# Optimization experiments

Measured on AMD Instinct MI355X. Metric: run time of the kernel, lower is better.

The kernel has to match this reference:

```python
import math
import jax, jax.numpy as jnp
from jax import lax
import numpy as np

D_MODEL = 1024
BATCH = 8
SEQ = 8192
DEPTH = 2

PLE_DIM = 256
D_FF = 2816
DA_QK_DIM = 64
DA_V_DIM = 2 * DA_QK_DIM
DA_HEADS = (D_MODEL // 2) // DA_V_DIM
DA_WIDTH = DA_HEADS * DA_V_DIM
SSM_GROUP = 16
SSM_WIDTH = D_MODEL // 4
SSM_GROUPS = SSM_WIDTH // SSM_GROUP
SSM_STATE = 64
SA_HEAD_DIM = 64
SA_WIDTH = D_MODEL // 4
SA_HEADS = SA_WIDTH // SA_HEAD_DIM
IDX_HEADS = 8
IDX_DIM = 32
TOPK_MAX = 256
REL_BUCKETS = 32
REL_MAX_DIST = 128
N_ATT_HEADS = DA_HEADS + SA_HEADS
Q_BLOCK = 128
D_MIX = DA_WIDTH + SSM_WIDTH + SA_WIDTH
ALPHA = (2 * DEPTH) ** 0.25
BETA = (8 * DEPTH) ** -0.25
LN_EPS = 1e-5
IN_SIZES = (DA_HEADS * 2 * DA_QK_DIM, DA_HEADS * 2 * DA_QK_DIM, DA_HEADS * DA_V_DIM,
            SSM_WIDTH,
            SA_HEADS * SA_HEAD_DIM, SA_HEAD_DIM, SA_HEAD_DIM,
            IDX_HEADS * IDX_DIM, IDX_DIM, IDX_HEADS)
IN_COLS = sum(IN_SIZES)


def layer_norm(x, g, b):
    xf = x.astype(jnp.float32)
    mu = xf.mean(-1, keepdims=True)
    var = jnp.square(xf - mu).mean(-1, keepdims=True)
    return ((xf - mu) * lax.rsqrt(var + LN_EPS) * g + b).astype(x.dtype)


def rms_norm(x, g):
    xf = x.astype(jnp.float32)
    return (xf * lax.rsqrt(jnp.mean(xf * xf, -1, keepdims=True) + LN_EPS) * g).astype(x.dtype)


def swiglu(x, w_gate, w_up, w_down):
    return (jax.nn.silu(x @ w_gate) * (x @ w_up)) @ w_down


def t5_bucket(rel):
    n = jnp.maximum(rel, 0)
    max_exact = REL_BUCKETS // 2
    nf = jnp.maximum(n, 1).astype(jnp.float32)
    large = max_exact + (jnp.log(nf / max_exact) / math.log(REL_MAX_DIST / max_exact)
                         * (REL_BUCKETS - max_exact)).astype(jnp.int32)
    large = jnp.minimum(large, REL_BUCKETS - 1)
    return jnp.where(n < max_exact, n, large)


def diff_attention(q, k, v, lam, bias_table):
    bsz, L, H = q.shape[0], q.shape[1], q.shape[2]
    nb = L // Q_BLOCK
    scale = DA_QK_DIM ** -0.5
    key_pos = jnp.arange(L)
    q_blocks = q.reshape(bsz, nb, Q_BLOCK, H, 2, DA_QK_DIM).swapaxes(0, 1)

    def block(args):
        qb, start = args
        qpos = start + jnp.arange(Q_BLOCK)
        rel = qpos[:, None] - key_pos[None, :]
        bias = bias_table[t5_bucket(rel)].transpose(2, 0, 1).astype(jnp.float32)
        s = jnp.einsum('bqhcd,bshcd->bhcqs', qb, k).astype(jnp.float32) * scale + bias[None, :, None]
        s = jnp.where(rel >= 0, s, -jnp.inf)
        pr = jax.nn.softmax(s, axis=-1)
        a = (pr[:, :, 0] - lam * pr[:, :, 1]).astype(v.dtype)
        return jnp.einsum('bhqs,bshe->bqhe', a, v)

    o = lax.map(block, (q_blocks, jnp.arange(nb) * Q_BLOCK))
    return o.swapaxes(0, 1).reshape(bsz, L, H, DA_V_DIM)


def _ssm_combine(e1, e2):
    a1r, a1i, b1r, b1i = e1
    a2r, a2i, b2r, b2i = e2
    return (a2r * a1r - a2i * a1i, a2r * a1i + a2i * a1r,
            a2r * b1r - a2i * b1i + b2r, a2r * b1i + a2i * b1r + b2i)


def s5_ssm(u, lam_re, lam_im, log_dt, b_re, b_im, c_re, c_im, d_skip, w_glu):
    f32 = jnp.float32
    bsz, L, _ = u.shape
    ug = u.reshape(bsz, L, SSM_GROUPS, SSM_GROUP).astype(f32)
    dt = jnp.exp(log_dt.astype(f32))[:, None]
    lr, li = lam_re.astype(f32), lam_im.astype(f32)
    mag = jnp.exp(lr * dt)
    ab_re, ab_im = mag * jnp.cos(li * dt), mag * jnp.sin(li * dt)
    den = lr * lr + li * li
    nr, ni = ab_re - 1.0, ab_im
    f_re, f_im = (nr * lr + ni * li) / den, (ni * lr - nr * li) / den
    br, bi = b_re.astype(f32), b_im.astype(f32)
    bb_re = f_re[..., None] * br - f_im[..., None] * bi
    bb_im = f_re[..., None] * bi + f_im[..., None] * br
    bu_re = jnp.einsum('gpc,blgc->blgp', bb_re, ug)
    bu_im = jnp.einsum('gpc,blgc->blgp', bb_im, ug)
    a_re = jnp.broadcast_to(ab_re, bu_re.shape)
    a_im = jnp.broadcast_to(ab_im, bu_re.shape)
    _, _, x_re, x_im = lax.associative_scan(_ssm_combine, (a_re, a_im, bu_re, bu_im), axis=1)
    y = (jnp.einsum('gcp,blgp->blgc', c_re.astype(f32), x_re)
         - jnp.einsum('gcp,blgp->blgc', c_im.astype(f32), x_im))
    y = y + d_skip.astype(f32).reshape(SSM_GROUPS, SSM_GROUP) * ug
    y = jax.nn.gelu(y.reshape(bsz, L, SSM_WIDTH))
    y = y * jax.nn.sigmoid(y @ w_glu.astype(f32))
    return y.astype(u.dtype)


def dsa_attention(q, k, v, qi, ki, wi, bias_table):
    bsz, L = q.shape[0], q.shape[1]
    topk = min(TOPK_MAX, L // 4)
    nb = L // Q_BLOCK
    key_pos = jnp.arange(L)
    scale = SA_HEAD_DIM ** -0.5
    w_scale = IDX_HEADS ** -0.5 * IDX_DIM ** -0.5

    def to_blocks(a):
        return a.reshape(bsz, nb, Q_BLOCK, *a.shape[2:]).swapaxes(0, 1)

    def block(args):
        qb, qib, wib, start = args
        qpos = start + jnp.arange(Q_BLOCK)
        iscore = jax.nn.relu(jnp.einsum('bqhd,bsd->bqhs', qib, ki).astype(jnp.float32))
        iscore = jnp.einsum('bqhs,bqh->bqs', iscore, wib.astype(jnp.float32) * w_scale)
        iscore = jnp.where(key_pos[None, :] <= qpos[:, None], iscore, -jnp.inf)
        _, idx = lax.top_k(iscore, topk)
        k_sel = jax.vmap(lambda kk, ii: kk[ii])(k, idx)
        v_sel = jax.vmap(lambda vv, ii: vv[ii])(v, idx)
        rel = qpos[None, :, None] - idx
        bias = bias_table[t5_bucket(rel)].transpose(0, 3, 1, 2).astype(jnp.float32)
        s = jnp.einsum('bqhd,bqkd->bhqk', qb, k_sel).astype(jnp.float32) * scale + bias
        s = jnp.where((rel >= 0)[:, None], s, -jnp.inf)
        pr = jax.nn.softmax(s, axis=-1).astype(v.dtype)
        return jnp.einsum('bhqk,bqkd->bqhd', pr, v_sel)

    o = lax.map(block, (to_blocks(q), to_blocks(qi), to_blocks(wi), jnp.arange(nb) * Q_BLOCK))
    return o.swapaxes(0, 1).reshape(bsz, L, SA_WIDTH)


def hybrid_mixer(x, w_in, w_o, lam_q1, lam_k1, lam_q2, lam_k2, lam_init, subln_g,
                 ssm_lam_re, ssm_lam_im, ssm_log_dt, ssm_b_re, ssm_b_im, ssm_c_re, ssm_c_im,
                 ssm_d, ssm_w_glu, rel_bias):
    bsz, L, _ = x.shape
    h = x @ w_in
    offsets = [int(o) for o in np.cumsum(IN_SIZES)[:-1]]
    da_q, da_k, da_v, ssm_u, sa_q, sa_k, sa_v, ix_q, ix_k, ix_w = jnp.split(h, offsets, axis=-1)
    lam = (jnp.exp(jnp.sum(lam_q1.astype(jnp.float32) * lam_k1))
           - jnp.exp(jnp.sum(lam_q2.astype(jnp.float32) * lam_k2)) + lam_init)
    o_da = diff_attention(da_q.reshape(bsz, L, DA_HEADS, 2, DA_QK_DIM),
                          da_k.reshape(bsz, L, DA_HEADS, 2, DA_QK_DIM),
                          da_v.reshape(bsz, L, DA_HEADS, DA_V_DIM),
                          lam, rel_bias[:, :DA_HEADS])
    o_da = (rms_norm(o_da, subln_g) * (1.0 - lam_init)).reshape(bsz, L, DA_WIDTH)
    o_ssm = s5_ssm(ssm_u, ssm_lam_re, ssm_lam_im, ssm_log_dt, ssm_b_re, ssm_b_im,
                   ssm_c_re, ssm_c_im, ssm_d, ssm_w_glu)
    o_sa = dsa_attention(sa_q.reshape(bsz, L, SA_HEADS, SA_HEAD_DIM), sa_k, sa_v,
                         ix_q.reshape(bsz, L, IDX_HEADS, IDX_DIM), ix_k, ix_w,
                         rel_bias[:, DA_HEADS:])
    return jnp.concatenate([o_da, o_ssm, o_sa], axis=-1) @ w_o


def setup_inputs(seed: int = 0) -> dict:
    key = jax.random.key(seed)
    ks = iter(jax.random.split(key, 40))
    f32 = jnp.float32

    def nrm(shape, scale):
        return jax.random.normal(next(ks), shape, f32) * scale

    def gain(shape):
        return 1.0 + nrm(shape, 0.02)

    N = DEPTH
    n_idx = jnp.arange(SSM_STATE, dtype=f32)
    log_dt = jax.random.uniform(next(ks), (N, SSM_GROUPS), f32, math.log(1e-3), math.log(1e-1))
    return {
        'x': nrm((BATCH, SEQ, D_MODEL), 1.0),
        'p': nrm((DEPTH, BATCH, SEQ, PLE_DIM), 1.0),
        'rel_bias': nrm((REL_BUCKETS, N_ATT_HEADS), 0.5),
        'ffn1_w_gate': nrm((N, D_MODEL, D_FF), D_MODEL ** -0.5),
        'ffn1_w_up': nrm((N, D_MODEL, D_FF), D_MODEL ** -0.5),
        'ffn1_w_down': nrm((N, D_FF, D_MODEL), D_FF ** -0.5 * BETA),
        'ln1_g': gain((N, D_MODEL)),
        'ln1_b': nrm((N, D_MODEL), 0.02),
        'w_in': nrm((N, D_MODEL, IN_COLS), D_MODEL ** -0.5),
        'w_o': nrm((N, D_MIX, D_MODEL), D_MIX ** -0.5 * BETA),
        'da_lam_q1': nrm((N, DA_QK_DIM), 0.1),
        'da_lam_k1': nrm((N, DA_QK_DIM), 0.1),
        'da_lam_q2': nrm((N, DA_QK_DIM), 0.1),
        'da_lam_k2': nrm((N, DA_QK_DIM), 0.1),
        'da_subln_g': gain((N, DA_V_DIM)),
        'ssm_lam_re': -0.5 + nrm((N, SSM_GROUPS, SSM_STATE), 0.01),
        'ssm_lam_im': jnp.pi * n_idx + nrm((N, SSM_GROUPS, SSM_STATE), 0.01),
        'ssm_log_dt': log_dt,
        'ssm_b_re': nrm((N, SSM_GROUPS, SSM_STATE, SSM_GROUP), (2.0 * SSM_GROUP) ** -0.5),
        'ssm_b_im': nrm((N, SSM_GROUPS, SSM_STATE, SSM_GROUP), (2.0 * SSM_GROUP) ** -0.5),
        'ssm_c_re': nrm((N, SSM_GROUPS, SSM_GROUP, SSM_STATE), SSM_STATE ** -0.5),
        'ssm_c_im': nrm((N, SSM_GROUPS, SSM_GROUP, SSM_STATE), SSM_STATE ** -0.5),
        'ssm_d': nrm((N, SSM_WIDTH), 1.0),
        'ssm_w_glu': nrm((N, SSM_WIDTH, SSM_WIDTH), SSM_WIDTH ** -0.5),
        'ln2_g': gain((N, D_MODEL)),
        'ln2_b': nrm((N, D_MODEL), 0.02),
# ... rest of the reference not shown
```

## Files before the change

### kernel.hip

```cpp
#include <hip/hip_runtime.h>
#include <hip/hip_cooperative_groups.h>
#include <stdint.h>
#include <math.h>
#include <stdio.h>
#include <string.h>
namespace cg = cooperative_groups;

#ifndef MULTI_LAUNCH
#define MULTI_LAUNCH 0
#endif

typedef unsigned short u16;
typedef __attribute__((ext_vector_type(8))) short bf16x8;
typedef __attribute__((ext_vector_type(4))) short s16x4;
typedef __attribute__((ext_vector_type(16))) float f32x16;
typedef __attribute__((ext_vector_type(4))) unsigned u32x4;
typedef __attribute__((ext_vector_type(2))) unsigned u32x2;

#define DI __device__ __forceinline__
#define MFMA32(a, b, c) __builtin_amdgcn_mfma_f32_32x32x16_bf16((a), (b), (c), 0, 0, 0)

constexpr int T_ = 65536;
constexpr int L_ = 8192;
constexpr int D_ = 1024;
constexpr int FF_ = 2816;
constexpr float ALPHA_ = 1.41421356237309515f;
constexpr float LN_EPS_ = 1e-5f;
constexpr float LOG2E_ = 1.44269504088896341f;
constexpr int LDS_BYTES = 73728;

constexpr size_t SZ_WGU = (size_t)5632 * 1024 * 2;
constexpr size_t SZ_WD = (size_t)1024 * 2816 * 2;
constexpr size_t SZ_WIN = (size_t)2560 * 1024 * 2;
constexpr size_t SZ_WO = (size_t)1024 * 1024 * 2;
constexpr size_t SZ_WGLU = (size_t)256 * 256 * 2;
constexpr size_t SZ_WPG = (size_t)1024 * 1024 * 2;
constexpr size_t SZ_WPP = (size_t)1024 * 256 * 2;
constexpr size_t OFF_WGU1 = 0;
constexpr size_t OFF_WD1 = OFF_WGU1 + 2 * SZ_WGU;
constexpr size_t OFF_WGU2 = OFF_WD1 + 2 * SZ_WD;
constexpr size_t OFF_WD2 = OFF_WGU2 + 2 * SZ_WGU;
constexpr size_t OFF_WIN = OFF_WD2 + 2 * SZ_WD;
constexpr size_t OFF_WO = OFF_WIN + 2 * SZ_WIN;
constexpr size_t OFF_WGLU = OFF_WO + 2 * SZ_WO;
constexpr size_t OFF_WPG = OFF_WGLU + 2 * SZ_WGLU;
constexpr size_t OFF_WPP = OFF_WPG + 2 * SZ_WPG;
constexpr size_t OFF_COEFA = OFF_WPP + 2 * SZ_WPP;
constexpr size_t OFF_COEFB = OFF_COEFA + 2 * 16 * 64 * 16;
constexpr size_t OFF_LAM = OFF_COEFB + 2 * 16 * 64 * 16 * 8;
constexpr size_t OFF_BIAS = OFF_LAM + 256;
constexpr size_t OFF_XB = OFF_BIAS + 8 * 129 * 4 + 32;
constexpr size_t OFF_PB = OFF_XB + (size_t)T_ * 1024 * 2;
constexpr size_t OFF_H = OFF_PB + (size_t)2 * T_ * 256 * 2;
constexpr size_t SZ_H = (size_t)384 << 20;
constexpr size_t OFF_CC = OFF_H + SZ_H;
constexpr size_t OFF_CANDK = OFF_CC + (size_t)T_ * 1024 * 2;
constexpr int CAP_ = 2048;
constexpr size_t OFF_CANDI = OFF_CANDK + (size_t)512 * 32 * CAP_ * 4;
constexpr size_t WS_END = OFF_CANDI + (size_t)512 * 32 * CAP_ * 2;
constexpr size_t MB_ = (size_t)1 << 20;
constexpr size_t M_QD = 0, M_KD = 64 * MB_, M_VT = 128 * MB_, M_U = 192 * MB_, M_QS = 256 * MB_, M_QI = 288 * MB_, M_YG = 320 * MB_,
                 M_KS = 352 * MB_, M_VS = 360 * MB_, M_KI = 368 * MB_, M_WI = 372 * MB_, M_SEND = 374 * MB_;

struct Params {
  const float* in[33];
  float* out;
  char* ws;
};

DI int tidx() { int t = threadIdx.x; asm volatile("" : "+v"(t)); return t; }
#define GAS __attribute__((address_space(1)))
DI size_t opaque0() { size_t z = 0; asm volatile("" : "+s"(z)); return z; }
DI char* WS(const Params& P) { return P.ws + opaque0(); }
DI float* OUTP(const Params& P) { return P.out + opaque0(); }
DI const float* INP(const Params& P, int i) { return P.in[i]; }
typedef __bf16 bf16v2_ __attribute__((ext_vector_type(2)));
typedef float f32v2_ __attribute__((ext_vector_type(2)));
DI u16 f2bf(float x) { const __bf16 h = (__bf16)x; return __builtin_bit_cast(u16, h); }
DI float bf2f(u16 v) { return __uint_as_float(((unsigned)v) << 16); }
DI unsigned pack2(float a, float b) { f32v2_ v; v.x = a; v.y = b; const bf16v2_ h = __builtin_convertvector(v, bf16v2_); return __builtin_bit_cast(unsigned, h); }
DI int crow(int i, int hh) { return (i & 3) + 8 * (i >> 2) + 4 * hh; }
DI float sigmoidf_(float x) { return __builtin_amdgcn_rcpf(1.f + __expf(-x)); }
DI float wave_sum(float v) { for (int o = 32; o > 0; o >>= 1) v += __shfl_xor(v, o); return v; }
DI float wave_max(float v) { for (int o = 32; o > 0; o >>= 1) v = fmaxf(v, __shfl_xor(v, o)); return v; }
DI f32x16 zero16() { f32x16 z; for (int i = 0; i < 16; i++) z[i] = 0.f; return z; }
DI bf16x8 pack8(const f32x16& x, int s) {
  union { unsigned u[4]; bf16x8 v; } t;
  t.u[0] = pack2(x[8 * s + 0], x[8 * s + 1]); t.u[1] = pack2(x[8 * s + 2], x[8 * s + 3]);
  t.u[2] = pack2(x[8 * s + 4], x[8 * s + 5]); t.u[3] = pack2(x[8 * s + 6], x[8 * s + 7]);
  return t.v;
}

constexpr int GS_ = 72;
constexpr int GT_ = 128 * GS_;

constexpr int GST_ = 32768;
DI void gemm_stage(const u16* __restrict__ A, int lda, const u16* __restrict__ B, int ldb, int kt, char* sbuf) {
  const int tid = tidx(), lane = tid & 63, wave = __builtin_amdgcn_readfirstlane(tid >> 6);
  const int pp = lane >> 4, pos = lane & 15;
#pragma unroll
  for (int i = 0; i < 4; i++) {
    const int blk = i * 4 + wave;
    const int p = blk * 4 + pp;
    const int row = 2 * p + (pos >> 3), c8 = (pos & 7) ^ (p & 7);
    const u16* ga = A + (size_t)row * lda + kt * 64 + c8 * 8;
    const u16* gb = B + (size_t)row * ldb + kt * 64 + c8 * 8;
    __builtin_amdgcn_global_load_lds((const GAS void*)ga, (__attribute__((address_space(3))) void*)(sbuf + blk * 1024), 16, 0, 0);
    __builtin_amdgcn_global_load_lds((const GAS void*)gb, (__attribute__((address_space(3))) void*)(sbuf + 16384 + blk * 1024), 16, 0, 0);
  }
}
DI void gemm_main(f32x16 (&acc)[2][2], const u16* __restrict__ A, int lda, const u16* __restrict__ B, int ldb, int K, u16* sm) {
  const int tid = tidx(), lane = tid & 63, wave = tid >> 6;
  const int wm = wave >> 1, wn = wave & 1, r = lane & 31, hh = lane >> 5;
  char* sb = (char*)sm;
  const int rowa = wm * 64 + r, rowb = wn * 64 + r;
  const int baseA = (rowa >> 1) * 256 + ((rowa & 1) << 7), xa = (rowa >> 1) & 7;
  const int baseB = 16384 + (rowb >> 1) * 256 + ((rowb & 1) << 7), xb = (rowb >> 1) & 7;
  const int nk = K >> 6;
  asm volatile("s_waitcnt vmcnt(0)" ::: "memory");
  __syncthreads();
#pragma unroll 1
  for (int kt = 0; kt < nk; kt++) {
    if (kt + 1 < nk) gemm_stage(A, lda, B, ldb, kt + 1, sb + ((kt + 1) & 1) * GST_);
    const char* st = sb + (kt & 1) * GST_;
#pragma unroll
    for (int ks = 0; ks < 4; ks++) {
      const int ca = ((ks * 2 + hh) ^ xa) << 4, cb = ((ks * 2 + hh) ^ xb) << 4;
      const bf16x8 fa0 = *(const bf16x8*)(st + baseA + ca);
      const bf16x8 fa1 = *(const bf16x8*)(st + baseA + 4096 + ca);
      const bf16x8 fb0 = *(const bf16x8*)(st + baseB + cb);
      const bf16x8 fb1 = *(const bf16x8*)(st + baseB + 4096 + cb);
      acc[0][0] = MFMA32(fa0, fb0, acc[0][0]); acc[0][1] = MFMA32(fa0, fb1, acc[0][1]);
      acc[1][0] = MFMA32(fa1, fb0, acc[1][0]); acc[1][1] = MFMA32(fa1, fb1, acc[1][1]);
    }
    asm volatile("s_waitcnt vmcnt(0)" ::: "memory");
    __syncthreads();
  }
}

DI bool tile_at(int it, int bid, int nb, int TM, int TN, int& tm, int& tn) {
  if ((nb & 7) == 0 && (TM & 63) == 0) {
    const int xcd = bid & 7, lw = bid >> 3, nlw = nb >> 3;
    const int lt = lw + it * nlw, per = (TM >> 3) * TN;
    if (lt >= per) return false;
    const int g = lt / (4 * TN), rem = lt - g * 4 * TN;
    tn = rem >> 2; tm = xcd * (TM >> 3) + g * 4 + (rem & 3);
    return true;
  } else {
    const int t = bid + it * nb;
    if (t >= TM * TN) return false;
    tn = t / TM; tm = t - tn * TM;
    return true;
  }
}

template <class AF, class BF, class EPI>
DI void gemm_phase(int TM, int TN, int K, int lda, int ldb, AF a_of, BF b_of, EPI epi, int bid, int nb, u16* sm) {
  int tm, tn;
  bool have = tile_at(0, bid, nb, TM, TN, tm, tn);
  __syncthreads();
  if (have) gemm_stage(a_of(tm), lda, b_of(tn), ldb, 0, (char*)sm);
  for (int it = 0; have; it++) {
    f32x16 acc[2][2] = {{zero16(), zero16()}, {zero16(), zero16()}};
    gemm_main(acc, a_of(tm), lda, b_of(tn), ldb, K, sm);
    int tm2 = 0, tn2 = 0;
    const bool have2 = tile_at(it + 1, bid, nb, TM, TN, tm2, tn2);
    if (have2) gemm_stage(a_of(tm2), lda, b_of(tn2), ldb, 0, (char*)sm);
    epi(acc, tm, tn);
    have = have2; tm = tm2; tn = tn2;
  }
  asm volatile("s_waitcnt vmcnt(0)" ::: "memory");
}

DI void transpose_job(const float* __restrict__ src, int K, int N, u16* __restrict__ dst, int mode, int bid, int nb, float* tile) {
  const int tid = tidx();
  const int tk = K >> 6, tn = (N + 63) >> 6;
  for (int t = bid; t < tk * tn; t += nb) {
    const int k0 = (t % tk) * 64, n0 = (t / tk) * 64;
    __syncthreads();
#pragma unroll 4
    for (int i = 0; i < 16; i++) {
      const int k = i * 4 + (tid >> 6), n = tid & 63;
      tile[k * 65 + n] = (n0 + n < N) ? src[(size_t)(k0 + k) * N + n0 + n] : 0.f;
    }
    __syncthreads();
#pragma unroll 4
    for (int i = 0; i < 16; i++) {
      const int n = i * 4 + (tid >> 6), k = tid & 63;
      const int ng = n0 + n;
      if (ng < N) {
        int row = ng;
        if (mode == 1) row = (ng >> 5) * 64 + (ng & 31);
        else if (mode == 2) row = (ng >> 5) * 64 + 32 + (ng & 31);
        dst[(size_t)row * K + k0 + k] = f2bf(tile[k * 65 + n]);
      }
    }
  }
}

DI void phase_prep(const Params& P, int bid, int nb, char* smem) {
  float* tile = (float*)smem;
  char* ws = WS(P);
  for (int l = 0; l < 2; l++) {
    transpose_job(INP(P, 3) + (size_t)l * 1024 * FF_, 1024, FF_, (u16*)(ws + OFF_WGU1 + l * SZ_WGU), 1, bid, nb, tile);
    transpose_job(INP(P, 4) + (size_t)l * 1024 * FF_, 1024, FF_, (u16*)(ws + OFF_WGU1 + l * SZ_WGU), 2, bid, nb, tile);
    transpose_job(INP(P, 5) + (size_t)l * FF_ * 1024, FF_, 1024, (u16*)(ws + OFF_WD1 + l * SZ_WD), 0, bid, nb, tile);
    transpose_job(INP(P, 26) + (size_t)l * 1024 * FF_, 1024, FF_, (u16*)(ws + OFF_WGU2 + l * SZ_WGU), 1, bid, nb, tile);
    transpose_job(INP(P, 27) + (size_t)l * 1024 * FF_, 1024, FF_, (u16*)(ws + OFF_WGU2 + l * SZ_WGU), 2, bid, nb, tile);
    transpose_job(INP(P, 28) + (size_t)l * FF_ * 1024, FF_, 1024, (u16*)(ws + OFF_WD2 + l * SZ_WD), 0, bid, nb, tile);
    transpose_job(INP(P, 8) + (size_t)l * 1024 * 2472, 1024, 2472, (u16*)(ws + OFF_WIN + l * SZ_WIN), 0, bid, nb, tile);
    transpose_job(INP(P, 9) + (size_t)l * 1024 * 1024, 1024, 1024, (u16*)(ws + OFF_WO + l * SZ_WO), 0, bid, nb, tile);
    transpose_job(INP(P, 23) + (size_t)l * 256 * 256, 256, 256, (u16*)(ws + OFF_WGLU + l * SZ_WGLU), 0, bid, nb, tile);
    transpose_job(INP(P, 30) + (size_t)l * 1024 * 1024, 1024, 1024, (u16*)(ws + OFF_WPG + l * SZ_WPG), 0, bid, nb, tile);
    transpose_job(INP(P, 29) + (size_t)l * 256 * 1024, 256, 1024, (u16*)(ws + OFF_WPP + l * SZ_WPP), 0, bid, nb, tile);
    u16* win = (u16*)(ws + OFF_WIN + l * SZ_WIN);
    for (int i = bid * 256 + tidx(); i < 88 * 1024; i += nb * 256) win[(size_t)2472 * 1024 + i] = 0;
  }
  const size_t gt = (size_t)bid * 256 + tidx(), gs = (size_t)nb * 256;
  {
    const float4* x4 = (const float4*)INP(P, 0);
    uint2* xb = (uint2*)(ws + OFF_XB);
    for (size_t i = gt; i < (size_t)T_ * 1024 / 4; i += gs) { float4 v = x4[i]; xb[i] = make_uint2(pack2(v.x, v.y), pack2(v.z, v.w)); }
    const float4* p4 = (const float4*)INP(P, 1);
    uint2* pb = (uint2*)(ws + OFF_PB);
    for (size_t i = gt; i < (size_t)2 * T_ * 256 / 4; i += gs) { float4 v = p4[i]; pb[i] = make_uint2(pack2(v.x, v.y), pack2(v.z, v.w)); }
  }
  if (gt < 2 * 16 * 64) {
    const int l = (int)gt >> 10, g = ((int)gt >> 6) & 15, p = (int)gt & 63;
    const int gi = (l * 16 + g) * 64 + p;
    const double lr = INP(P, 15)[gi], li = INP(P, 16)[gi];
    const double dt = exp((double)INP(P, 17)[l * 16 + g]);
    const double mag = exp(lr * dt);
    const double ar = mag * cos(li * dt), ai = mag * sin(li * dt);
    const double mag5 = exp(512.0 * lr * dt);
    const double a5r = mag5 * cos(512.0 * li * dt), a5i = mag5 * sin(512.0 * li * dt);
    ((float4*)(ws + OFF_COEFA))[gi] = make_float4((float)ar, (float)ai, (float)a5r, (float)a5i);
    const double den = lr * lr + li * li, nr = ar - 1.0, ni = ai;
    const double fr = (nr * lr + ni * li) / den, fi = (ni * lr - nr * li) / den;
    float2* cb = (float2*)(ws + OFF_COEFB) + (size_t)gi * 16;
    for (int c = 0; c < 16; c++) {
      const double br = INP(P, 18)[(size_t)gi * 16 + c], bi = INP(P, 19)[(size_t)gi * 16 + c];
      cb[c] = make_float2((float)(fr * br - fi * bi), (float)(fr * bi + fi * br));
    }
  }
  if (gt < 8 * 129) {
    const int hd = (int)gt / 129, n = (int)gt - hd * 129;
    int bk = n;
    if (n >= 16) { bk = 16 + (int)(log((double)n / 16.0) / log(8.0) * 16.0); bk = bk < 31 ? bk : 31; }
    ((float*)(ws + OFF_BIAS))[gt] = INP(P, 2)[bk * 8 + hd];
  }
  if (gt < 2) {
    const int l = (int)gt;
    float s1 = 0.f, s2 = 0.f;
    for (int i = 0; i < 64; i++) { s1 += INP(P, 10)[l * 64 + i] * INP(P, 11)[l * 64 + i]; s2 += INP(P, 12)[l * 64 + i] * INP(P, 13)[l * 64 + i]; }
    const float lam_init = 0.8f - 0.6f * expf(-0.3f * (float)l);
    ((float*)(ws + OFF_LAM))[l] = expf(s1) - expf(s2) + lam_init;
  }
}

DI void phase_ffn_up(const u16* __restrict__ Xb, const u16* __restrict__ Wgu, u16* __restrict__ H, int bid, int nb, u16* sm) {
  const int lane = tidx() & 63, wave = tidx() >> 6, wm = wave >> 1, wn = wave & 1, r = lane & 31, hh = lane >> 5;
  gemm_phase(512, 44, 1024, 1024, 1024,
    [&](int tm) { return Xb + (size_t)tm * 128 * 1024; }, [&](int tn) { return Wgu + (size_t)tn * 128 * 1024; },
    [&](f32x16 (&acc)[2][2], int tm, int tn) {
      const int j = tn * 64 + wn * 32 + r;
#pragma unroll
      for (int mi = 0; mi < 2; mi++)
#pragma unroll
        for (int i = 0; i < 16; i++) {
          const int row = tm * 128 + wm * 64 + mi * 32 + crow(i, hh);
          const float g = acc[mi][0][i], u = acc[mi][1][i];
          H[(size_t)row * FF_ + j] = f2bf(g * sigmoidf_(g) * u);
        }
    }, bid, nb, sm);
}

DI void phase_ffn_down(const u16* __restrict__ H, const u16* __restrict__ Wd, const float* xin, float* xout, const u16* __restrict__ ple, int bid, int nb, u16* sm) {
  const int lane = tidx() & 63, wave = tidx() >> 6, wm = wave >> 1, wn = wave & 1, r = lane & 31, hh = lane >> 5;
  gemm_phase(512, 8, FF_, FF_, FF_,
    [&](int tm) { return H + (size_t)tm * 128 * FF_; }, [&](int tn) { return Wd + (size_t)tn * 128 * FF_; },
    [&](f32x16 (&acc)[2][2], int tm, int tn) {
#pragma unroll
      for (int mi = 0; mi < 2; mi++)
#pragma unroll
        for (int ni = 0; ni < 2; ni++)
#pragma unroll
          for (int i = 0; i < 16; i++) {
            const size_t o = (size_t)(tm * 128 + wm * 64 + mi * 32 + crow(i, hh)) * 1024 + tn * 128 + wn * 64 + ni * 32 + r;
            float v = ALPHA_ * xin[o] + 0.5f * acc[mi][ni][i];
            if (ple) v += bf2f(ple[o]);
            xout[o] = v;
          }
    }, bid, nb, sm);
}

DI void phase_w_o(const u16* __restrict__ CC, const u16* __restrict__ Wo, float* x, int bid, int nb, u16* sm) {
  const int lane = tidx() & 63, wave = tidx() >> 6, wm = wave >> 1, wn = wave & 1, r = lane & 31, hh = lane >> 5;
  gemm_phase(512, 8, 1024, 1024, 1024,
    [&](int tm) { return CC + (size_t)tm * 128 * 1024; }, [&](int tn) { return Wo + (size_t)tn * 128 * 1024; },
    [&](f32x16 (&acc)[2][2], int tm, int tn) {
#pragma unroll
      for (int mi = 0; mi < 2; mi++)
#pragma unroll
        for (int ni = 0; ni < 2; ni++)
#pragma unroll
          for (int i = 0; i < 16; i++) {
            const size_t o = (size_t)(tm * 128 + wm * 64 + mi * 32 + crow(i, hh)) * 1024 + tn * 128 + wn * 64 + ni * 32 + r;
            x[o] = ALPHA_ * x[o] + acc[mi][ni][i];
          }
    }, bid, nb, sm);
}

DI void phase_glu(const u16* __restrict__ Yg, const u16* __restrict__ Wglu, u16* __restrict__ CC, int bid, int nb, u16* sm) {
  const int lane = tidx() & 63, wave = tidx() >> 6, wm = wave >> 1, wn = wave & 1, r = lane & 31, hh = lane >> 5;
  gemm_phase(512, 2, 256, 256, 256,
    [&](int tm) { return Yg + (size_t)tm * 128 * 256; }, [&](int tn) { return Wglu + (size_t)tn * 128 * 256; },
    [&](f32x16 (&acc)[2][2], int tm, int tn) {
#pragma unroll
      for (int mi = 0; mi < 2; mi++)
#pragma unroll
        for (int ni = 0; ni < 2; ni++)
#pragma unroll
          for (int i = 0; i < 16; i++) {
            const int row = tm * 128 + wm * 64 + mi * 32 + crow(i, hh), col = tn * 128 + wn * 64 + ni * 32 + r;
            const float y = bf2f(Yg[(size_t)row * 256 + col]);
            CC[(size_t)row * 1024 + 512 + col] = f2bf(y * sigmoidf_(acc[mi][ni][i]));
          }
    }, bid, nb, sm);
}

DI void phase_ple(const u16* __restrict__ Xb, const u16* __restrict__ Wpg, const u16* __restrict__ Pb, const u16* __restrict__ Wpp, u16* ple, int bid, int nb, u16* sm) {
  const int lane = tidx() & 63, wave = tidx() >> 6, wm = wave >> 1, wn = wave & 1, r = lane & 31, hh = lane >> 5;
  gemm_phase(512, 8, 1024, 1024, 1024,
    [&](int tm) { return Xb + (size_t)tm * 128 * 1024; }, [&](int tn) { return Wpg + (size_t)tn * 128 * 1024; },
    [&](f32x16 (&acc)[2][2], int tm, int tn) {
#pragma unroll
      for (int mi = 0; mi < 2; mi++)
#pragma unroll
        for (int ni = 0; ni < 2; ni++)
#pragma unroll
          for (int i = 0; i < 16; i++) {
            const size_t o = (size_t)(tm * 128 + wm * 64 + mi * 32 + crow(i, hh)) * 1024 + tn * 128 + wn * 64 + ni * 32 + r;
            ple[o] = f2bf(sigmoidf_(acc[mi][ni][i]));
          }
    }, bid, nb, sm);
  gemm_phase(512, 8, 256, 256, 256,
    [&](int tm) { return Pb + (size_t)tm * 128 * 256; }, [&](int tn) { return Wpp + (size_t)tn * 128 * 256; },
    [&](f32x16 (&acc)[2][2], int tm, int tn) {
#pragma unroll
      for (int mi = 0; mi < 2; mi++)
#pragma unroll
        for (int ni = 0; ni < 2; ni++)
#pragma unroll
          for (int i = 0; i < 16; i++) {
// ... 376 lines not shown
    dst[0] = src[0]; dst[1] = src[1]; dst[2] = src[2]; dst[3] = src[3];
    sWi[tid] = Wi[(tokb + q0) * 8 + tid];
  }
  int pass = radix ? 0 : 4;
  bool fast = false;
#pragma unroll 1
  while (true) {
    __syncthreads();
    if (pass < 4) { for (int i = tid; i < 32 * 257; i += 256) hist[i] = 0u; }
    __syncthreads();
    const unsigned pref = meta[r];
    const unsigned krem = meta[32 + r];
    auto elems = [&](const f32x16& sc, const int kt, const int lim) __attribute__((always_inline)) {
      if (pass == 0) {
#pragma unroll
        for (int i = 0; i < 16; i++) {
          const int kp = kt * 32 + crow(i, hh);
          const unsigned key = sortkey(sc[i]);
          const unsigned bin = (kp <= lim) ? (key >> 24) : 256u;
          atomicAdd(&hist[r * 257 + bin], 1u);
        }
      } else if (pass < 4) {
        const int sh = 24 - 8 * pass;
#pragma unroll
        for (int i = 0; i < 16; i++) {
          const int kp = kt * 32 + crow(i, hh);
          const unsigned key = sortkey(sc[i]);
          if ((key >> (sh + 8)) == pref && kp <= lim) atomicAdd(&hist[r * 257 + ((key >> sh) & 255u)], 1u);
        }
      } else if (pass == 5) {
        unsigned mc = 0u, ms = 0u;
        unsigned keys[16];
#pragma unroll
        for (int i = 0; i < 16; i++) {
          const int kp = kt * 32 + crow(i, hh);
          keys[i] = sortkey(sc[i]);
          const unsigned bt = keys[i] >> 16;
          const bool valid = (kp <= lim);
          ms |= (valid && bt > pref) ? (1u << i) : 0u;
          mc |= (valid && bt == pref) ? (1u << i) : 0u;
        }
        unsigned base_c = 0u, base_s = 0u;
        if (mc) base_c = atomicAdd(&meta[128 + r], (unsigned)__popc(mc));
        if (ms) base_s = atomicAdd(&meta[64 + r], (unsigned)__popc(ms));
#pragma unroll
        for (int i = 0; i < 16; i++) {
          const int kp = kt * 32 + crow(i, hh);
          if ((mc >> i) & 1u) {
            const unsigned cp = base_c + (unsigned)__popc(mc & ((1u << i) - 1u));
            if (cp < (unsigned)CAPL_) { lK[r * CAPL_ + cp] = keys[i]; lI[r * CAPL_ + cp] = (u16)kp; }
          }
          if ((ms >> i) & 1u) {
            const unsigned pos = base_s + (unsigned)__popc(ms & ((1u << i) - 1u));
            if (pos < 256u) sidx[r * 256 + pos] = (u16)kp;
          }
        }
      } else {
#pragma unroll
        for (int i = 0; i < 16; i++) {
          const int kp = kt * 32 + crow(i, hh);
          const unsigned key = sortkey(sc[i]);
          bool sel = (kp <= lim);
          if (radix) {
            sel = sel && (key >= pref);
            if (sel && key == pref) sel = atomicAdd(&meta[96 + r], 1u) < krem;
          }
          if (sel) { const unsigned pos = atomicAdd(&meta[64 + r], 1u); if (pos < 256u) sidx[r * 256 + pos] = (u16)kp; }
        }
      }
    };
    const int klast = nk32 - 1;
    bf16x8 nA0 = {0, 0, 0, 0, 0, 0, 0, 0}, nA1 = nA0, nB0 = nA0, nB1 = nA0;
    if (wave < nk32) {
      const int ka = wave, kb2 = min(wave + 4, klast);
      nA0 = *(const bf16x8*)(Ki + (tokb + ka * 32 + r) * 32 + hh * 8);
      nA1 = *(const bf16x8*)(Ki + (tokb + ka * 32 + r) * 32 + 16 + hh * 8);
      nB0 = *(const bf16x8*)(Ki + (tokb + kb2 * 32 + r) * 32 + hh * 8);
      nB1 = *(const bf16x8*)(Ki + (tokb + kb2 * 32 + r) * 32 + 16 + hh * 8);
    }
#pragma unroll 1
    for (int kt = wave; kt < nk32; kt += 8) {
      const bf16x8 kA0 = nA0, kA1 = nA1, kB0 = nB0, kB1 = nB1;
      {
        const int ka = min(kt + 8, klast), kb2 = min(kt + 12, klast);
        nA0 = *(const bf16x8*)(Ki + (tokb + ka * 32 + r) * 32 + hh * 8);
        nA1 = *(const bf16x8*)(Ki + (tokb + ka * 32 + r) * 32 + 16 + hh * 8);
        nB0 = *(const bf16x8*)(Ki + (tokb + kb2 * 32 + r) * 32 + hh * 8);
        nB1 = *(const bf16x8*)(Ki + (tokb + kb2 * 32 + r) * 32 + 16 + hh * 8);
      }
      f32x16 scA = zero16(), scB = zero16();
#pragma unroll 2
      for (int hd = 0; hd < 8; hd++) {
        const bf16x8 q0f = *(const bf16x8*)(sQi + r * 528 + hd * 64 + hh * 16);
        const bf16x8 q1f = *(const bf16x8*)(sQi + r * 528 + hd * 64 + 32 + hh * 16);
        const float w = sWi[r * 8 + hd];
        f32x16 sa = MFMA32(kA0, q0f, zero16());
        f32x16 sb = MFMA32(kB0, q0f, zero16());
        sa = MFMA32(kA1, q1f, sa);
        sb = MFMA32(kB1, q1f, sb);
#pragma unroll
        for (int i = 0; i < 16; i++) {
          scA[i] += __int_as_float(max(__float_as_int(sa[i]), 0)) * w;
          scB[i] += __int_as_float(max(__float_as_int(sb[i]), 0)) * w;
        }
      }
      elems(scA, kt, (kt == qt) ? qp : 0x7fffffff);
      if (kt + 4 < nk32) elems(scB, kt + 4, (kt + 4 == qt) ? qp : 0x7fffffff);
    }
    __syncthreads();
    if (pass < 4) {
      for (int j = 0; j < 8; j++) {
        const int qq = wave * 8 + j;
        const unsigned k = meta[32 + qq];
        unsigned c4[4]; unsigned tot = 0;
#pragma unroll
        for (int e = 0; e < 4; e++) { c4[e] = hist[qq * 257 + 255 - 4 * lane - e]; tot += c4[e]; }
        unsigned incl = tot;
        for (int o = 1; o < 64; o <<= 1) { const unsigned t = __shfl_up(incl, o); if (lane >= o) incl += t; }
        unsigned run = incl - tot;
#pragma unroll
        for (int e = 0; e < 4; e++) {
          if (run < k && run + c4[e] >= k) {
            meta[qq] = (meta[qq] << 8) | (unsigned)(255 - 4 * lane - e); meta[32 + qq] = k - run;
            if (pass == 1 && c4[e] > (unsigned)CAPL_) meta[192] = 1u;
          }
          run += c4[e];
        }
      }
    }
    if (pass >= 4) break;
    if (pass == 1) { __syncthreads(); fast = (meta[192] == 0u); pass = fast ? 5 : 2; } else pass++;
  }
  __syncthreads();
  if (fast) {
#pragma unroll 1
    for (int j = 0; j < 8; j++) {
      const int qq = wave * 8 + j;
      const int c = min((int)meta[128 + qq], CAPL_);
      const unsigned k = meta[32 + qq];
      const bool in = lane < c;
      const unsigned mykey = in ? lK[qq * CAPL_ + lane] : 0u;
      const unsigned myidx = in ? (unsigned)lI[qq * CAPL_ + lane] : 0u;
      unsigned rank = 0u;
      for (int t = 0; t < c; t++) {
        const unsigned ok = __shfl(mykey, t);
        rank += (ok > mykey || (ok == mykey && t < lane)) ? 1u : 0u;
      }
      const bool sel = in && (rank < k);
      const unsigned long long m = __ballot(sel);
      const unsigned base = meta[64 + qq];
      if (sel) {
        const unsigned pos = base + (unsigned)__popcll(m & ((1ull << lane) - 1ull));
        if (pos < 256u) sidx[qq * 256 + pos] = (u16)myidx;
      }
      __builtin_amdgcn_wave_barrier();
      if (lane == 0) meta[64 + qq] = base + (unsigned)__popcll(m);
    }
    __syncthreads();
  }
  float* myP = sP + wave * 1024;
  (void)sQ;
#pragma unroll 1
  for (int j = 0; j < 8; j++) {
    const int qq = wave * 8 + j;
    const int qpos = q0 + qq;
    const size_t tok = tokb + qpos;
    const int n = min((int)meta[64 + qq], 256);
    __syncthreads();
    bf16x8 qf[4];
#pragma unroll
    for (int ks = 0; ks < 4; ks++) {
      bf16x8 z = {0, 0, 0, 0, 0, 0, 0, 0};
      if (r < 4) z = *(const bf16x8*)(Qs + tok * 256 + r * 64 + ks * 16 + hh * 8);
      qf[ks] = z;
    }
#pragma unroll 4
    for (int kb = 0; kb < 8; kb++) {
      const int jj = kb * 32 + r;
      const int kidx = (jj < n) ? (int)sidx[qq * 256 + jj] : 0;
      const u16* kp = Ks + (tokb + kidx) * 64 + hh * 8;
      bf16x8 kf[4];
#pragma unroll
      for (int ks = 0; ks < 4; ks++) kf[ks] = *(const bf16x8*)(kp + ks * 16);
      f32x16 sacc = zero16();
#pragma unroll
      for (int ks = 0; ks < 4; ks++) sacc = MFMA32(kf[ks], qf[ks], sacc);
      if (r < 4) {
#pragma unroll
        for (int i = 0; i < 16; i++) myP[(kb * 32 + crow(i, hh)) * 4 + r] = sacc[i];
      }
    }
    __syncthreads();
    float sc[4][4];
#pragma unroll
    for (int rd = 0; rd < 4; rd++) {
      const int jj = rd * 64 + lane;
      const bool valid = jj < n;
      const int kidx = valid ? (int)sidx[qq * 256 + jj] : 0;
      const int dist = min(max(qpos - kidx, 0), 128);
      const float4 d = *(const float4*)(myP + jj * 4);
      sc[rd][0] = valid ? d.x * 0.125f + sbias[0 * 129 + dist] : -INFINITY;
      sc[rd][1] = valid ? d.y * 0.125f + sbias[1 * 129 + dist] : -INFINITY;
      sc[rd][2] = valid ? d.z * 0.125f + sbias[2 * 129 + dist] : -INFINITY;
      sc[rd][3] = valid ? d.w * 0.125f + sbias[3 * 129 + dist] : -INFINITY;
    }
#pragma unroll
    for (int hd = 0; hd < 4; hd++) {
      float mx = fmaxf(fmaxf(sc[0][hd], sc[1][hd]), fmaxf(sc[2][hd], sc[3][hd]));
      mx = wave_max(mx);
      float sm = 0.f;
#pragma unroll
      for (int rd = 0; rd < 4; rd++) { sc[rd][hd] = __expf(sc[rd][hd] - mx); sm += sc[rd][hd]; }
      sm = wave_sum(sm);
      const float inv = 1.f / sm;
#pragma unroll
      for (int rd = 0; rd < 4; rd++) sc[rd][hd] *= inv;
    }
#pragma unroll
    for (int rd = 0; rd < 4; rd++) *(float4*)(myP + (rd * 64 + lane) * 4) = make_float4(sc[rd][0], sc[rd][1], sc[rd][2], sc[rd][3]);
    __syncthreads();
    const int g = lane >> 3, c8 = lane & 7;
    float acc[32];
#pragma unroll
    for (int i = 0; i < 32; i++) acc[i] = 0.f;
#pragma unroll 16
    for (int it = 0; it < 32; it++) {
      const int jj = it * 8 + g;
      const int kidx = (jj < n) ? (int)sidx[qq * 256 + jj] : 0;
      const float4 pj = *(const float4*)(myP + jj * 4);
      const u32x4 vv = *(const u32x4*)(Vs + (tokb + kidx) * 64 + c8 * 8);
      const float vf[8] = {bf2f((u16)(vv.x & 0xffff)), bf2f((u16)(vv.x >> 16)), bf2f((u16)(vv.y & 0xffff)), bf2f((u16)(vv.y >> 16)),
                           bf2f((u16)(vv.z & 0xffff)), bf2f((u16)(vv.z >> 16)), bf2f((u16)(vv.w & 0xffff)), bf2f((u16)(vv.w >> 16))};
#pragma unroll
      for (int e = 0; e < 8; e++) {
        acc[0 * 8 + e] += pj.x * vf[e]; acc[1 * 8 + e] += pj.y * vf[e];
        acc[2 * 8 + e] += pj.z * vf[e]; acc[3 * 8 + e] += pj.w * vf[e];
      }
    }
    const bool b5 = lane & 32, b4 = lane & 16, b3 = lane & 8;
    float w16[16], w8[8], w4[4];
#pragma unroll
    for (int i = 0; i < 16; i++) { const float snd = b5 ? acc[i] : acc[i + 16]; const float rcv = __shfl_xor(snd, 32); w16[i] = (b5 ? acc[i + 16] : acc[i]) + rcv; }
#pragma unroll
    for (int i = 0; i < 8; i++) { const float snd = b4 ? w16[i] : w16[i + 8]; const float rcv = __shfl_xor(snd, 16); w8[i] = (b4 ? w16[i + 8] : w16[i]) + rcv; }
#pragma unroll
    for (int i = 0; i < 4; i++) { const float snd = b3 ? w8[i] : w8[i + 4]; const float rcv = __shfl_xor(snd, 8); w4[i] = (b3 ? w8[i + 4] : w8[i]) + rcv; }
    const int hd = (b5 ? 2 : 0) + (b4 ? 1 : 0);
    *(uint2*)(CC + tok * 1024 + 768 + hd * 64 + c8 * 8 + (b3 ? 4 : 0)) = make_uint2(pack2(w4[0], w4[1]), pack2(w4[2], w4[3]));
  }
}

DI void phase_mix1(const Params& P, int layer, int bid, int nb, char* smem) {
  char* mb = WS(P) + OFF_H;
  for (int w = bid * 4 + (tidx() >> 6); w < 2048; w += nb * 4) ssm_scan<false>(P, layer, w, mb, smem);
  for (int j = 0;; j++) {
    const int idx = (j & 1) ? (j * nb + (nb - 1 - bid)) : (j * nb + bid);
    if (j * nb >= 2048) break;
    if (idx >= 2048) continue;
    const int qt = 255 - (idx >> 3), b = idx & 7;
    dsa_item(P, layer, b, qt, mb, smem);
  }
  for (int j = 0;; j++) {
    const int idx = (j & 1) ? (j * nb + (nb - 1 - bid)) : (j * nb + bid);
    if (j * nb >= 2048) break;
    if (idx >= 2048) continue;
    const int qt = 63 - (idx >> 5), bh = idx & 31;
    da_item(P, layer, bh >> 2, bh & 3, qt, mb, smem);
  }
}

DI void phase_mix2(const Params& P, int layer, int bid, int nb, char* smem) {
  char* mb = WS(P) + OFF_H;
  for (int w = bid * 4 + (tidx() >> 6); w < 2048; w += nb * 4) ssm_scan<true>(P, layer, w, mb, smem);
}

DI void run_phase(const Params& P, int ph, int bid, int nb, char* smem) {
  char* ws = WS(P);
  u16* sm = (u16*)smem;
  if (ph == 0) { phase_prep(P, bid, nb, smem); return; }
  const int l = (ph - 1) / 12, s = (ph - 1) % 12;
  u16* Xb = (u16*)(ws + OFF_XB);
  u16* H = (u16*)(ws + OFF_H);
  u16* CC = (u16*)(ws + OFF_CC);
  float* X = OUTP(P);
  switch (s) {
    case 0: phase_ffn_up(Xb, (const u16*)(ws + OFF_WGU1 + l * SZ_WGU), H, bid, nb, sm); break;
    case 1: phase_ffn_down(H, (const u16*)(ws + OFF_WD1 + l * SZ_WD), (l == 0) ? INP(P, 0) : (const float*)X, X, nullptr, bid, nb, sm); break;
    case 2: phase_ln(X, Xb, INP(P, 6) + l * 1024, INP(P, 7) + l * 1024, bid, nb); break;
    case 3: phase_w_in(Xb, (const u16*)(ws + OFF_WIN + l * SZ_WIN), ws + OFF_H, bid, nb, sm); break;
    case 4: phase_mix1(P, l, bid, nb, smem); break;
    case 5: phase_mix2(P, l, bid, nb, smem); break;
    case 6: phase_glu((const u16*)(ws + OFF_H + M_YG), (const u16*)(ws + OFF_WGLU + l * SZ_WGLU), CC, bid, nb, sm); break;
    case 7: phase_w_o(CC, (const u16*)(ws + OFF_WO + l * SZ_WO), X, bid, nb, sm); break;
    case 8: phase_ln(X, Xb, INP(P, 24) + l * 1024, INP(P, 25) + l * 1024, bid, nb); break;
    case 9:
      phase_ffn_up(Xb, (const u16*)(ws + OFF_WGU2 + l * SZ_WGU), H, bid, nb, sm);
      phase_ple(Xb, (const u16*)(ws + OFF_WPG + l * SZ_WPG), (const u16*)(ws + OFF_PB) + (size_t)l * T_ * 256, (const u16*)(ws + OFF_WPP + l * SZ_WPP), CC, bid, nb, sm);
      break;
    case 10: phase_ffn_down(H, (const u16*)(ws + OFF_WD2 + l * SZ_WD), X, X, CC, bid, nb, sm); break;
    case 11: phase_ln(X, Xb, INP(P, 31) + l * 1024, INP(P, 32) + l * 1024, bid, nb); break;
  }
}

constexpr int NPHASES = 25;

__global__ void __launch_bounds__(256, 2) mega(Params P, int ph0, int ph1) {
  extern __shared__ __attribute__((aligned(16))) char smem[];
  cg::grid_group grid = cg::this_grid();
  const int bid = blockIdx.x, nb = gridDim.x;
#ifndef DUP_MASK
#define DUP_MASK 0
#endif
#define PHASE(k) if (ph0 <= (k) && (k) < ph1) { \
    if ((k) > 0 && ((DUP_MASK >> (((k) - 1) % 12)) & 1)) { run_phase(P, (k), bid, nb, smem); grid.sync(); } \
    run_phase(P, (k), bid, nb, smem); if ((k) + 1 < ph1) grid.sync(); }
  PHASE(0) PHASE(1) PHASE(2) PHASE(3) PHASE(4) PHASE(5) PHASE(6) PHASE(7) PHASE(8) PHASE(9) PHASE(10) PHASE(11) PHASE(12)
  PHASE(13) PHASE(14) PHASE(15) PHASE(16) PHASE(17) PHASE(18) PHASE(19) PHASE(20) PHASE(21) PHASE(22) PHASE(23) PHASE(24)
#undef PHASE
}

extern "C" void kernel_launch(void* const* d_in, const int* in_sizes, int n_in, void* d_out, int out_size, void* d_ws, size_t ws_size, hipStream_t stream) {
  static int grid_blocks = 0;
  if (grid_blocks == 0) {
    if (n_in != 33 || ws_size < WS_END) { fprintf(stderr, "kernel_launch: need 33 inputs and %zu bytes of ws (got %d, %zu)\n", (size_t)WS_END, n_in, ws_size); grid_blocks = -1; return; }
    int dev = 0, cus = 0, per_cu = 0;
    (void)hipGetDevice(&dev);
    (void)hipDeviceGetAttribute(&cus, hipDeviceAttributeMultiprocessorCount, dev);
    (void)hipFuncSetAttribute((const void*)mega, hipFuncAttributeMaxDynamicSharedMemorySize, LDS_BYTES);
    (void)hipOccupancyMaxActiveBlocksPerMultiprocessor(&per_cu, (const void*)mega, 256, LDS_BYTES);
    if (per_cu < 1) per_cu = 1;
    if (per_cu > 2) per_cu = 2;
    grid_blocks = cus * per_cu;
    fprintf(stderr, "kernel_launch: cus %d per_cu %d grid %d\n", cus, per_cu, grid_blocks);
  }
  if (grid_blocks < 0) return;
  Params p;
  memset(&p, 0, sizeof(p));
  for (int i = 0; i < 33; i++) p.in[i] = (const float*)d_in[i];
  p.out = (float*)d_out;
  p.ws = (char*)d_ws;
#if MULTI_LAUNCH
  for (int ph = 0; ph < NPHASES; ph++) {
    hipLaunchKernelGGL(mega, dim3(grid_blocks), dim3(256), LDS_BYTES, stream, p, ph, ph + 1);
  }
#else
  int ph0 = 0, ph1 = NPHASES;
  void* args[] = {&p, &ph0, &ph1};
  hipError_t e = hipLaunchCooperativeKernel((const void*)mega, dim3(grid_blocks), dim3(256), args, LDS_BYTES, stream);
  if (e != hipSuccess) fprintf(stderr, "cooperative launch failed: %s (grid %d)\n", hipGetErrorString(e), grid_blocks);
#endif
}
```

Before: 17.96 ms.

## Replace cooperative grid.sync with hierarchical per-XCD atomic barrier

Adds a two-level grid barrier in which blocks first arrive on a per-XCD counter, and one leader per XCD then syncs on a top-level counter before releasing its XCD. It replaces the cooperative-groups grid.sync between phases (after phase 0) and is meant to cut the cross-die atomic traffic and latency of each of the roughly 24 grid barriers. The barrier state is zeroed with a memset before every launch and the per-XCD block counts are cached in LDS. It adds spin timeouts and depends on the undocumented hardware register that reports the XCC id, so a wrong id or a timeout could silently break synchronization.

```diff
diff --git a/kernel.hip b/kernel.hip
--- a/kernel.hip
+++ b/kernel.hip
@@ -49,7 +49,8 @@
 constexpr size_t OFF_COEFB = OFF_COEFA + 2 * 16 * 64 * 16;
 constexpr size_t OFF_LAM = OFF_COEFB + 2 * 16 * 64 * 16 * 8;
 constexpr size_t OFF_BIAS = OFF_LAM + 256;
-constexpr size_t OFF_XB = OFF_BIAS + 8 * 129 * 4 + 32;
+constexpr size_t OFF_XBAR = OFF_BIAS + 8 * 129 * 4 + 32;
+constexpr size_t OFF_XB = OFF_XBAR + 16384;
 constexpr size_t OFF_PB = OFF_XB + (size_t)T_ * 1024 * 2;
 constexpr size_t OFF_H = OFF_PB + (size_t)2 * T_ * 256 * 2;
 constexpr size_t SZ_H = (size_t)384 << 20;
@@ -1032,18 +1033,92 @@
   }
 }
 
+#define XB_TMO      128
+#define XB_XCNT(j)  (256  + 64 * (j))
+#define XB_XSUB(j)  (1280 + 64 * (j))
+#define XB_XGEN(j)  (2304 + 64 * (j))
+#define XB_TOP      3328
+#define XB_TOPGEN   3392
+#define XCD_BAR_WORDS 3456
+#define XB_SPIN_CAP (1u << 22)
+#define LAS __attribute__((address_space(3)))
+
+__device__ __forceinline__ unsigned xb_ld(unsigned* p)              { return __hip_atomic_load(p, __ATOMIC_RELAXED, __HIP_MEMORY_SCOPE_AGENT); }
+__device__ __forceinline__ unsigned xb_add(unsigned* p, unsigned v) { return __hip_atomic_fetch_add(p, v, __ATOMIC_RELAXED, __HIP_MEMORY_SCOPE_AGENT); }
+__device__ __forceinline__ unsigned xb_xcc_id() { return (unsigned)__builtin_amdgcn_s_getreg((3 << 11) | 20) & 0xFu; }
+#define XB_SPIN(cond, bar) do { unsigned _sp = 0; while (cond) { __builtin_amdgcn_s_sleep(1); \
+    if ((++_sp & 255u) == 0u) { if (xb_ld(&(bar)[XB_TMO])) break; if (_sp > XB_SPIN_CAP) { atomicAdd(&(bar)[XB_TMO], 1u); break; } } } } while (0)
+
+struct XcdBarrier {
+    unsigned* bar; unsigned x;
+    volatile LAS unsigned* st;
+};
+
+__device__ __forceinline__ XcdBarrier xcd_barrier_post(unsigned* bar, volatile LAS unsigned* st) {
+    XcdBarrier b; b.bar = bar; b.x = xb_xcc_id(); b.st = st;
+    if (threadIdx.x == 0) (void)xb_add(&bar[XB_XCNT(b.x)], 1u);
+    return b;
+}
+__device__ __forceinline__ void xcd_barrier_complete(unsigned* bar, unsigned x, unsigned& nloc, unsigned& nx) {
+    const unsigned G = gridDim.x * gridDim.y * gridDim.z;
+    unsigned sum, cnt, mine, sp = 0u;
+    for (;;) {
+        sum = 0u; cnt = 0u; mine = 0u;
+#pragma unroll
+        for (unsigned j = 0; j < 16; ++j) { const unsigned c = xb_ld(&bar[XB_XCNT(j)]); sum += c; cnt += (c > 0u) ? 1u : 0u; mine = (j == x) ? c : mine; }
+        if (sum == G) break;
+        __builtin_amdgcn_s_sleep(1);
+        if ((++sp & 255u) == 0u) { if (xb_ld(&bar[XB_TMO])) break; if (sp > XB_SPIN_CAP) { atomicAdd(&bar[XB_TMO], 1u); break; } }
+    }
+    nloc = mine > 0u ? mine : 1u; nx = cnt > 0u ? cnt : 1u;
+}
+
+__device__ __forceinline__ void xcd_barrier(const XcdBarrier& b) {
+    asm volatile("s_waitcnt vmcnt(0)" ::: "memory");
+    __syncthreads();
+    if (threadIdx.x == 0) {
+        unsigned* bar = b.bar;
+        __builtin_amdgcn_s_waitcnt(0);
+        unsigned nloc = b.st[0], nx = b.st[1];
+        if (nloc == 0u) { xcd_barrier_complete(bar, b.x, nloc, nx); b.st[0] = nloc; b.st[1] = nx; }
+        const unsigned old = xb_add(&bar[XB_XSUB(b.x)], 1u);
+        const unsigned gen = old / nloc;
+        if (old + 1u == (gen + 1u) * nloc) {
+            __builtin_amdgcn_fence(__ATOMIC_RELEASE, "agent");
+            asm volatile("s_waitcnt vmcnt(0)" ::: "memory");
+            const unsigned og = xb_add(&bar[XB_TOP], 1u);
+            const unsigned tg = og / nx;
+            if (og + 1u == (tg + 1u) * nx) xb_add(&bar[XB_TOPGEN], 1u);
+            else XB_SPIN(xb_ld(&bar[XB_TOPGEN]) == tg, bar);
+            __builtin_amdgcn_fence(__ATOMIC_ACQUIRE, "agent");
+            xb_add(&bar[XB_XGEN(b.x)], 1u);
+            asm volatile("s_waitcnt vmcnt(0)" ::: "memory");
+        } else {
+            XB_SPIN(xb_ld(&bar[XB_XGEN(b.x)]) == gen, bar);
+            __builtin_amdgcn_fence(__ATOMIC_ACQUIRE, "agent");
+            asm volatile("s_waitcnt vmcnt(0)" ::: "memory");
+        }
+    }
+    __syncthreads();
+}
+
+
 constexpr int NPHASES = 25;
 
 __global__ void __launch_bounds__(256, 2) mega(Params P, int ph0, int ph1) {
   extern __shared__ __attribute__((aligned(16))) char smem[];
   cg::grid_group grid = cg::this_grid();
   const int bid = blockIdx.x, nb = gridDim.x;
+  volatile LAS unsigned* xst = (volatile LAS unsigned*)(smem + 73712);
+  if (threadIdx.x == 0) { xst[0] = 0u; xst[1] = 0u; xst[2] = 0u; xst[3] = 0u; }
+  __syncthreads();
+  const XcdBarrier xbar = xcd_barrier_post((unsigned*)(P.ws + OFF_XBAR), xst);
 #ifndef DUP_MASK
 #define DUP_MASK 0
 #endif
 #define PHASE(k) if (ph0 <= (k) && (k) < ph1) { \
     if ((k) > 0 && ((DUP_MASK >> (((k) - 1) % 12)) & 1)) { run_phase(P, (k), bid, nb, smem); grid.sync(); } \
-    run_phase(P, (k), bid, nb, smem); if ((k) + 1 < ph1) grid.sync(); }
+    run_phase(P, (k), bid, nb, smem); if ((k) + 1 < ph1) { if ((k) == 0) grid.sync(); else xcd_barrier(xbar); } }
   PHASE(0) PHASE(1) PHASE(2) PHASE(3) PHASE(4) PHASE(5) PHASE(6) PHASE(7) PHASE(8) PHASE(9) PHASE(10) PHASE(11) PHASE(12)
   PHASE(13) PHASE(14) PHASE(15) PHASE(16) PHASE(17) PHASE(18) PHASE(19) PHASE(20) PHASE(21) PHASE(22) PHASE(23) PHASE(24)
 #undef PHASE
@@ -1075,6 +1150,7 @@
   }
 #else
   int ph0 = 0, ph1 = NPHASES;
+  (void)hipMemsetAsync((char*)d_ws + OFF_XBAR, 0, XCD_BAR_WORDS * 4, stream);
   void* args[] = {&p, &ph0, &ph1};
   hipError_t e = hipLaunchCooperativeKernel((const void*)mega, dim3(grid_blocks), dim3(256), args, LDS_BYTES, stream);
   if (e != hipSuccess) fprintf(stderr, "cooperative launch failed: %s (grid %d)\n", hipGetErrorString(e), grid_blocks);
```

Result: faster. 17.40 ms (-3.2%).
